# Kernel optimization log

Hardware: AMD Instinct MI355X
Metric: run time of the kernel (lower is better)

## Reference

```python
import math
import jax, jax.numpy as jnp
from jax import lax

D_MODEL = 1024
BATCH = 16
SEQ = 256
DEPTH = 2
DEC_BATCH = 4
DEC_SEQ = 2048
PAST_LEN = 512

GRID_W = 64
N_EVEN = (DEPTH + 1) // 2
N_ODD = DEPTH // 2
MLSTM_HEADS = 4
MLSTM_WIDTH = D_MODEL // 2
MLSTM_HD = MLSTM_WIDTH // MLSTM_HEADS
MLSTM_CHUNK = 64
HYENA_WIDTH = D_MODEL // 2
N_BANDS = 16
FILTER_EMB = 2 * N_BANDS + 1
FILTER_HIDDEN = 64
DECAY_FAST = 0.3
DECAY_SLOW = 1.5
DECAY_TARGET = 1e-2
NA_HEADS = 16
NA_HD = D_MODEL // NA_HEADS
NA_KH = 8
NA_KW = 16
Q_BLOCK = 128
FF = 2816
CONV_W = 3
EPS = 1e-6
IN_AB = 4 * MLSTM_WIDTH + 4 * MLSTM_HEADS + 3 * HYENA_WIDTH


F32 = jnp.float32


def rmsnorm(x, g):
    x32 = x.astype(F32)
    y = x32 * lax.rsqrt(jnp.mean(x32 * x32, axis=-1, keepdims=True) + EPS)
    return (y * g.astype(F32)).astype(x.dtype)


def dwconv3(x, w):
    xp = jnp.pad(x, ((0, 0), (1, 1), (0, 0)))
    return xp[:, :-2] * w[0] + xp[:, 1:-1] * w[1] + xp[:, 2:] * w[2]


def adaln(cvec, w, b):
    mod = jax.nn.silu(cvec) @ w + b
    return jnp.split(mod[:, None, :], 6, axis=-1)


def mlstm_chunked(q, k, v, ig, lf, C0, n0, m0):
    B, H, L, d = q.shape
    nc = L // MLSTM_CHUNK

    def to_chunks(t):
        return jnp.moveaxis(t.reshape((B, H, nc, MLSTM_CHUNK) + t.shape[3:]), 2, 0)

    lower = jnp.tril(jnp.ones((MLSTM_CHUNK, MLSTM_CHUNK), dtype=bool))

    def step(carry, xs):
        C, n, m = carry
        qc, kc, vc, ic, fc = xs
        b = jnp.cumsum(fc, axis=-1)
        dmat = jnp.where(lower, b[..., :, None] - b[..., None, :] + ic[..., None, :], -jnp.inf)
        m_inter = b + m[..., None]
        m_t = jnp.maximum(m_inter, jnp.max(dmat, axis=-1))
        s = jnp.exp(dmat - m_t[..., None]) * jnp.einsum('bhtd,bhsd->bhts', qc, kc)
        sc = jnp.exp(m_inter - m_t)
        num = sc[..., None] * jnp.einsum('bhtd,bhde->bhte', qc, C) + jnp.einsum('bhts,bhse->bhte', s, vc)
        den = sc * jnp.einsum('bhtd,bhd->bht', qc, n) + jnp.sum(s, axis=-1)
        hc = num / jnp.maximum(jnp.abs(den), jnp.exp(-m_t))[..., None]
        b_end = b[..., -1]
        to_end = b_end[..., None] - b + ic
        m_new = jnp.maximum(b_end + m, jnp.max(to_end, axis=-1))
        w = jnp.exp(to_end - m_new[..., None])
        decay = jnp.exp(b_end + m - m_new)
        C_new = decay[..., None, None] * C + jnp.einsum('bhs,bhsd,bhse->bhde', w, kc, vc)
        n_new = decay[..., None] * n + jnp.einsum('bhs,bhsd->bhd', w, kc)
        return (C_new, n_new, m_new), hc

    xs = (to_chunks(q), to_chunks(k), to_chunks(v), to_chunks(ig), to_chunks(lf))
    (C, n, m), hs = lax.scan(step, (C0, n0, m0), xs)
    return jnp.moveaxis(hs, 0, 2).reshape(B, H, L, d), (C, n, m)


def mlstm_bidir(q, k, v, gates, state0):
    B, L, _ = q.shape

    def heads(t):
        return t.astype(F32).reshape(B, L, MLSTM_HEADS, MLSTM_HD).transpose(0, 2, 1, 3)

    qh, kh, vh = heads(q), heads(k) * (MLSTM_HD ** -0.5), heads(v)
    g = gates.astype(F32).transpose(0, 2, 1)
    i_f, f_f, i_b, f_b = jnp.split(g, 4, axis=1)
    C0, n0, m0 = state0[0].astype(F32), state0[1].astype(F32), state0[2].astype(F32)
    h_f, (Cf, nf, mf) = mlstm_chunked(qh, kh, vh, i_f, jax.nn.log_sigmoid(f_f), C0[:, 0], n0[:, 0], m0[:, 0])

    def flip(t):
        return jnp.flip(t, axis=2)

    h_b, (Cb, nb, mb) = mlstm_chunked(flip(qh), flip(kh), flip(vh), flip(i_b), flip(jax.nn.log_sigmoid(f_b)),
                                      C0[:, 1], n0[:, 1], m0[:, 1])
    h = h_f + flip(h_b)
    state = (jnp.stack([Cf, Cb], axis=1), jnp.stack([nf, nb], axis=1), jnp.stack([mf, mb], axis=1))
    return h, state


def hyena_filters(L, w1, b1, w2, b2, w3, freq):
    t = jnp.linspace(0.0, 1.0, L, dtype=F32)[:, None]
    wpos = 2.0 * math.pi * jnp.arange(L, dtype=F32)[:, None] / L
    bands = jnp.linspace(1e-4, N_BANDS - 1, N_BANDS, dtype=F32)[None, :]
    z = jnp.concatenate([t, jnp.cos(bands * wpos), -jnp.sin(bands * wpos)], axis=-1)
    fr = freq.astype(F32)
    hdn = jnp.sin(fr * (z @ w1.astype(F32) + b1.astype(F32)))
    hdn = jnp.sin(fr * (hdn @ w2.astype(F32) + b2.astype(F32)))
    filt = hdn @ w3.astype(F32)
    max_decay = math.log(DECAY_TARGET) / DECAY_FAST
    min_decay = math.log(DECAY_TARGET) / DECAY_SLOW
    deltas = jnp.abs(jnp.linspace(min_decay, max_decay, HYENA_WIDTH, dtype=F32))
    decay = jnp.exp(-t * jnp.concatenate([deltas, deltas])[None, :])
    filt = filt * decay
    return filt[:, :HYENA_WIDTH], filt[:, HYENA_WIDTH:]


def long_conv_bidir(u, h_past, h_future):
    B, L, C = u.shape
    two_sided = jnp.concatenate([h_past, jnp.zeros((1, C), F32), h_future[1:][::-1]], axis=0)
    U = jnp.fft.rfft(u, n=2 * L, axis=1)
    K = jnp.fft.rfft(two_sided, axis=0)
    return jnp.fft.irfft(U * K[None], n=2 * L, axis=1)[:, :L]


def mixer_ab(h, state0, w_in, b_gates, w_conv_qk, g_head, w_conv_hy, w_f1, b_f1, w_f2, b_f2, w_f3, freq,
             hy_bias, w_out):
    B, L, _ = h.shape
    MW = MLSTM_WIDTH
    proj = h @ w_in
    qk_raw = proj[..., :2 * MW]
    v_m = proj[..., 2 * MW:3 * MW]
    o_pre = proj[..., 3 * MW:4 * MW]
    gates = proj[..., 4 * MW:4 * MW + 4 * MLSTM_HEADS] + b_gates
    hy = proj[..., 4 * MW + 4 * MLSTM_HEADS:]
    qk = jax.nn.silu(dwconv3(qk_raw, w_conv_qk))
    hm, state = mlstm_bidir(qk[..., :MW], qk[..., MW:], v_m, gates, state0)
    hm = hm * lax.rsqrt(jnp.mean(hm * hm, axis=-1, keepdims=True) + EPS)
    hm = hm.transpose(0, 2, 1, 3).reshape(B, L, MW) * g_head.astype(F32)
    y_m = (hm * jax.nn.sigmoid(o_pre.astype(F32))).astype(h.dtype)
    hy = dwconv3(hy, w_conv_hy)
    v_h, x1, x2 = jnp.split(hy, 3, axis=-1)
    u = (x1 * v_h).astype(F32)
    h_past, h_future = hyena_filters(L, w_f1, b_f1, w_f2, b_f2, w_f3, freq)
    y_h = x2.astype(F32) * (long_conv_bidir(u, h_past, h_future) + hy_bias.astype(F32) * u)
    out = jnp.concatenate([y_m, y_h.astype(h.dtype)], axis=-1) @ w_out
    return out, (state[0].astype(h.dtype), state[1].astype(h.dtype), state[2].astype(h.dtype))


def na_heads(t):
    B, L, _ = t.shape
    return t.reshape(B, L, NA_HEADS, NA_HD).transpose(0, 2, 1, 3)


def dense_attention(q, k, v):
    B, H, L, d = q.shape
    nb = L // Q_BLOCK
    qb = jnp.moveaxis(q.reshape(B, H, nb, Q_BLOCK, d), 2, 0)

    def block(qi):
        s = jnp.einsum('bhqd,bhkd->bhqk', qi, k).astype(F32) * (d ** -0.5)
        p = jax.nn.softmax(s, axis=-1)
        return jnp.einsum('bhqk,bhkd->bhqd', p.astype(v.dtype), v)

    o = lax.map(block, qb)
    return jnp.moveaxis(o, 0, 2).reshape(B, H, L, d)


def mixer_c_context(h, w_in, w_out):
    B, L, _ = h.shape
    q, k, v = jnp.split(h @ w_in, 3, axis=-1)
    q, k, v = na_heads(q), na_heads(k), na_heads(v)
    o = dense_attention(q, k, v)
    return o.transpose(0, 2, 1, 3).reshape(B, L, D_MODEL) @ w_out, k, v


def na_attention(q, k, v, k_ctx, v_ctx, rpb):
    B, H, L, d = q.shape
    R = L // GRID_W
    kh = min(NA_KH, R)
    rows = jnp.arange(R)
    cols = jnp.arange(GRID_W)
    r_start = jnp.clip(rows - kh // 2, 0, R - kh)
    key_rows = r_start[:, None] + jnp.arange(kh)[None, :]
    c_start = jnp.clip(cols - NA_KW // 2, 0, GRID_W - NA_KW)
    col_mask = (cols[None, :] >= c_start[:, None]) & (cols[None, :] < c_start[:, None] + NA_KW)
    qg = q.reshape(B, H, R, GRID_W, d) * (d ** -0.5)
    kg = k.reshape(B, H, R, GRID_W, d)[:, :, key_rows]
    vg = v.reshape(B, H, R, GRID_W, d)[:, :, key_rows]
    s_loc = jnp.einsum('bhrqd,bhrjwd->bhrqjw', qg, kg).astype(F32)
    idx_r = key_rows - rows[:, None] + (NA_KH - 1)
    idx_c = jnp.clip(cols[None, :] - cols[:, None] + (NA_KW - 1), 0, 2 * NA_KW - 2)
    bias = rpb[:, idx_r[:, None, :, None], idx_c[None, :, None, :]]
    s_loc = jnp.where(col_mask[:, None, :], s_loc + bias.astype(F32)[None], -jnp.inf)
    s_ctx = jnp.einsum('bhrqd,bhnd->bhrqn', qg, k_ctx).astype(F32)
    n_loc = kh * GRID_W
    s = jnp.concatenate([s_loc.reshape(B, H, R, GRID_W, n_loc), s_ctx], axis=-1)
    p = jax.nn.softmax(s, axis=-1).astype(v.dtype)
    p_loc = p[..., :n_loc].reshape(B, H, R, GRID_W, kh, GRID_W)
    p_ctx = p[..., n_loc:]
    o = jnp.einsum('bhrqjw,bhrjwd->bhrqd', p_loc, vg) + jnp.einsum('bhrqn,bhnd->bhrqd', p_ctx, v_ctx)
    return o.reshape(B, H, L, d)


def mixer_c_latent(h, k_ctx, v_ctx, w_in, rpb, w_out):
    B, L, _ = h.shape
    q, k, v = jnp.split(h @ w_in, 3, axis=-1)
    o = na_attention(na_heads(q), na_heads(k), na_heads(v), k_ctx, v_ctx, rpb)
    return o.transpose(0, 2, 1, 3).reshape(B, L, D_MODEL) @ w_out


def conv_ffn(h, w_up, w_conv, w_down):
    a, g = jnp.split(h @ w_up, 2, axis=-1)
    return (jax.nn.gelu(dwconv3(a, w_conv)) * g) @ w_down


def setup_inputs(seed: int = 0) -> dict:
    key = jax.random.key(seed)
    ks = jax.random.split(key, 40)

    def nrm(i, shape, scale):
        return jax.random.normal(ks[i], shape, F32) * scale

    D = D_MODEL
    H = MLSTM_HEADS
    gate_noise = nrm(10, (N_EVEN, 4, H), 0.1)
    f_bias = jnp.linspace(3.0, 6.0, H, dtype=F32)[None, :]
    b_gates = jnp.concatenate([gate_noise[:, 0], gate_noise[:, 1] + f_bias,
                               gate_noise[:, 2], gate_noise[:, 3] + f_bias], axis=-1)
    return {
        'x_prompt': nrm(0, (BATCH, SEQ, D), 1.0),
# ... rest of the reference not shown
```

## Files before the change

### kernel.hip

```cpp
#include <hip/hip_runtime.h>
#include <cstdio>
#include <cstdint>
namespace pg8 {
#define PG8_LAS __attribute__((address_space(3)))
typedef unsigned short bf16_t;
typedef short bf16x8 __attribute__((ext_vector_type(8)));
typedef float f32x4 __attribute__((ext_vector_type(4)));
typedef unsigned u32x4 __attribute__((ext_vector_type(4)));
constexpr int BM = 256, BK = 64, HALF = 128, HTB = HALF * BK * 2  , STAGE_BYTES = 8 * HTB, NXCD = 8, WGM = 8;

__host__ __device__ __forceinline__ int lds_byte(int r, int c) { const int st = (r >> 4) * 2 + (c >> 5), rr = r & 15, cc = c & 31, ob = rr * 64 + cc * 2; return st * 1024 + (ob ^ (((ob >> 9) & 1) << 5)); }
__host__ __device__ __forceinline__ void stage_rc(int b, int& R, int& C) { const int st = b / 1024, sb = b % 1024, swz = sb ^ (((sb >> 9) & 1) << 5); R = (st >> 1) * 16 + swz / 64; C = (st & 1) * 32 + (swz % 64) / 2; }
__host__ __device__ __forceinline__ int perm32(int rho) { const int n = rho >> 4, i = rho & 15; return 8 * (i >> 2) + 4 * n + (i & 3); }

struct Unit { int pm, pn; };
struct Gemm { const bf16_t* A; const bf16_t* Bt; int M, N, K; };

struct StaticOrder {
    int nM, nN, nwg, G, c;
    __host__ __device__ void init(int M, int N, int G_, int c_) { nM = M / BM; nN = N / BM; nwg = nM * nN; G = G_; c = c_; }
    __host__ __device__ bool next(int i, Unit& u) const {
        const long L = (long)i * G + c; if (L >= nwg) return false;
        int wgid = (int)L; { const int q = nwg / NXCD, r = nwg % NXCD, xcd = wgid % NXCD, off = wgid / NXCD; wgid = (xcd < r ? xcd * (q + 1) : r * (q + 1) + (xcd - r) * q) + off; }
        const int nig = WGM * nN, gid = wgid / nig, fm = gid * WGM, gsz = (nM - fm) < WGM ? (nM - fm) : WGM;
// ... 388 lines not shown
        } else {
            XB_SPIN(xb_ld(&bar[XB_XGEN(b.x)]) == gen, bar);
            __builtin_amdgcn_fence(__ATOMIC_ACQUIRE, "agent");
            asm volatile("s_waitcnt vmcnt(0)" ::: "memory");
        }
    }
    __syncthreads();
}

struct Args { const float* in[33]; float* out; unsigned char* ws; int ph_lo, ph_hi; };
enum { I_XP = 0, I_XS, I_STC, I_STN, I_STM, I_CK, I_CV, I_C, I_CCTX, I_WADA, I_BADA, I_GMIX, I_GFFN, I_GFIN, I_WINAB, I_BGATES, I_WCQK, I_GMLSTM, I_WCHY,
       I_WF1, I_BF1, I_WF2, I_BF2, I_WF3, I_FREQ, I_HYB, I_WOUTAB, I_WINC, I_RPB, I_WOUTC, I_WUP, I_WCFFN, I_WDOWN };

DI void row_seq(int row, int& base, int& L) { if (row < MPR) { base = row & ~255; L = 256; } else { base = MPR + ((row - MPR) & ~2047); L = 2048; } }
DI int row_vec(int row) { return row < MPR ? 4 : ((row - MPR) >> 11); }
template <bool FFN_PERM = false> DI void p0_transpose_tile(const float* W, int K, int N, int Npad, bf16* WT, LAS float* T, int item, int tid) {
    const int nblk = Npad / 256, kb = item / nblk, nb = item % nblk, k0 = 64 * kb, n0 = 256 * nb;
    __syncthreads();
    { const int col = n0 + (tid & 63) * 4; const bool ok = col < N; const float* src = W + (size_t)k0 * N + col;
      f32x4 v[8];
#pragma unroll
      for (int i = 0; i < 8; ++i) { const int kk = i * 8 + (tid >> 6); v[i] = ok ? *(const f32x4*)(src + (size_t)kk * N) : (f32x4){0.f, 0.f, 0.f, 0.f}; }
#pragma unroll
      for (int i = 0; i < 8; ++i) { const int kk = i * 8 + (tid >> 6); *(LAS f32x4*)(T + kk * 260 + (tid & 63) * 4) = v[i]; } }
    __syncthreads();
#pragma unroll
    for (int j = 0; j < 4; ++j) { const int n = tid & 255, kg = (tid >> 8) + 2 * j; const LAS float* p = T + (8 * kg) * 260 + n;
        u32x4 o; o.x = pk2(p[0], p[260]); o.y = pk2(p[520], p[780]); o.z = pk2(p[1040], p[1300]); o.w = pk2(p[1560], p[1820]);
        int dr = n0 + n;
        if (FFN_PERM) { const int gsel = dr >= 2816, c = gsel ? dr - 2816 : dr; dr = (c >> 7) * 256 + gsel * 128 + (c & 127); }
        *(u32x4*)(WT + (size_t)dr * K + k0 + 8 * kg) = o; }
}
DI void p0_filter_stage1(const Args& a, int L, int p0, int gcol0, float* H2, LAS float* T, int tid, int lane, int wave) {
    const float* b1 = a.in[I_BF1]; const float* b2 = a.in[I_BF2]; const float* fr = a.in[I_FREQ];
    LAS float* w1s = T; LAS float* w2s = T + 2112; LAS float* hs = T + 2112 + 4096;
    __syncthreads();
    for (int i = tid; i < 2112; i += NTHR) w1s[i] = a.in[I_WF1][i];
    for (int i = tid; i < 4096; i += NTHR) w2s[i] = a.in[I_WF2][i];
    __syncthreads();
    const int p = p0 + lane; const float tpos = (float)p / (float)(L - 1), wrev = (float)p / (float)L;
    float z[33]; z[0] = tpos;
#pragma unroll
    for (int k = 0; k < 16; ++k) { const float band = 1e-4f + (float)k * ((15.0f - 1e-4f) / 15.0f); const float rv = band * wrev; const float ph = 6.283185307179586f * (rv - floorf(rv));
        z[1 + k] = __cosf(ph); z[17 + k] = -__sinf(ph); }
#pragma unroll
    for (int jj = 0; jj < 8; ++jj) { const int j = 8 * wave + jj; float t = b1[j];
#pragma unroll
        for (int i = 0; i < 33; ++i) t += z[i] * w1s[i * 64 + j];
        hs[j * 64 + lane] = sinf(fr[j] * t); }
    __syncthreads();
    float acc[8];
#pragma unroll
    for (int jj = 0; jj < 8; ++jj) acc[jj] = b2[8 * wave + jj];
#pragma unroll 8
    for (int i = 0; i < 64; ++i) { const float hv = hs[i * 64 + lane]; const LAS float* wr = w2s + i * 64 + 8 * wave;
#pragma unroll
        for (int jj = 0; jj < 8; ++jj) acc[jj] += hv * wr[jj]; }
#pragma unroll
    for (int jj = 0; jj < 8; ++jj) { const int j = 8 * wave + jj; H2[(size_t)j * 2304 + gcol0 + lane] = sinf(fr[j] * acc[jj]); }
}
DI void p1_filter_stage2(const Args& a, int L, int p0, int gcol0, int cb, const float* H2, bf16* R, LAS float* w3t, int lane) {
    const float* w3 = a.in[I_WF3];
    const int p = p0 + lane; const float tpos = (float)p / (float)(L - 1);
    float h2[64];
#pragma unroll
    for (int i = 0; i < 64; ++i) h2[i] = H2[(size_t)i * 2304 + gcol0 + lane];
#pragma unroll
    for (int r = 0; r < 16; ++r) { const int i = (lane >> 4) + 4 * r; w3t[(lane & 15) * 64 + i] = w3[i * 1024 + cb * 16 + (lane & 15)]; }
    LDS_WAIT(); asm volatile("" ::: "memory");
    const float mind = -3.0701134573f, maxd = -15.3505672866f;
#pragma unroll 2
    for (int cc = 0; cc < 16; ++cc) { const int c = cb * 16 + cc, c5 = c & 511; float t0 = 0.f, t1 = 0.f, t2 = 0.f, t3 = 0.f;
#pragma unroll
        for (int q = 0; q < 16; ++q) { const f32x4 w = *(const LAS f32x4*)(w3t + cc * 64 + 4 * q); t0 += h2[4 * q] * w[0]; t1 += h2[4 * q + 1] * w[1]; t2 += h2[4 * q + 2] * w[2]; t3 += h2[4 * q + 3] * w[3]; }
        const float delta = fabsf(mind + (float)c5 * ((maxd - mind) / 511.0f)); const float v = ((t0 + t1) + (t2 + t3)) * __expf(-tpos * delta);
        const bf16 vb = (bf16)(pk2(v, 0.f) & 0xffffu);
        if (c < 512) { R[(size_t)c * (2 * L) + (L - p)] = vb; if (p == 0) R[(size_t)c * (2 * L)] = 0; }
        else if (p >= 1) R[(size_t)c5 * (2 * L) + (L + p)] = vb; }
    LDS_WAIT(); asm volatile("" ::: "memory");
}
DI void bg_convert(const Args& a, LAS unsigned char* lds, int set, int widx, int nw, int tid) {
    unsigned char* ws = a.ws; LAS float* T = (LAS float*)lds;
    constexpr int I2 = 16 * 12, I3 = 16 * 4, I4 = 16 * 22, I5 = 44 * 4;
    if (set == 0) { for (int r = widx; r < I4 + I5; r += nw) {
            if (r < I4) p0_transpose_tile<true>(a.in[I_WUP], 1024, 5632, 5632, (bf16*)(ws + WS_WUP), T, r, tid);
            else p0_transpose_tile(a.in[I_WDOWN], 2816, 1024, 1024, (bf16*)(ws + WS_WDN), T, r - I4, tid); } }
    else { for (int r0 = widx; r0 < I2 + I3 + I4 + I5; r0 += nw) { int r = r0;
            if (r < I2) { p0_transpose_tile(a.in[I_WINC], 1024, 3072, 3072, (bf16*)(ws + WS_WC), T, r, tid); continue; } r -= I2;
            if (r < I3) { p0_transpose_tile(a.in[I_WOUTC], 1024, 1024, 1024, (bf16*)(ws + WS_WOC), T, r, tid); continue; } r -= I3;
            if (r < I4) { p0_transpose_tile<true>(a.in[I_WUP] + (size_t)1024 * 5632, 1024, 5632, 5632, (bf16*)(ws + WS_WUP) + (size_t)5632 * 1024, T, r, tid); continue; } r -= I4;
            p0_transpose_tile(a.in[I_WDOWN] + (size_t)2816 * 1024, 2816, 1024, 1024, (bf16*)(ws + WS_WDN) + (size_t)1024 * 2816, T, r, tid); } }
    __syncthreads();
}
DI void ph_prologue(const Args& a, LAS unsigned char* lds, int tid, int lane, int wave, int bid, int G) {
    unsigned char* ws = a.ws;
    constexpr int NF1 = 36, NA = 192, I0 = 16 * 15, I1 = 16 * 4, NT = I0 + I1;
    LAS float* T = (LAS float*)lds;
#ifndef MK_P0A
#define MK_P0A 1
#define MK_P0T 1
#define MK_P0F 1
#endif
    for (int rep_ = 0; rep_ < (MK_P0A > MK_P0T ? (MK_P0A > MK_P0F ? MK_P0A : MK_P0F) : (MK_P0T > MK_P0F ? MK_P0T : MK_P0F)); ++rep_)
    for (int it0 = bid; it0 < NF1 + NA + NT; it0 += G) {
        if (it0 < NF1) { if (rep_ < MK_P0F) p0_filter_stage1(a, it0 < 32 ? 2048 : 256, it0 < 32 ? 64 * it0 : 64 * (it0 - 32), 64 * it0, (float*)(ws + WS_H2), T, tid, lane, wave); continue; }
        const int it = it0 - NF1;
        if (it < NA ? rep_ >= MK_P0A : rep_ >= MK_P0T) continue;
        if (it < NA) {
            const int l = it / 96, rem = it % 96, cb = rem >> 5, ks = rem & 31;
            __syncthreads();
            if (tid < 160) { const int v = tid >> 5, k = tid & 31; const float cv = v < 4 ? a.in[I_C][v * 1024 + ks * 32 + k] : a.in[I_CCTX][ks * 32 + k]; T[tid] = silu_f(cv); }
            __syncthreads();
            const int col = cb * 2048 + tid * 4; const float* w = a.in[I_WADA] + ((size_t)(l * 1024 + ks * 32)) * 6144 + col;
            f32x4 a0 = {0.f, 0.f, 0.f, 0.f}, a1 = a0, a2 = a0, a3 = a0, a4 = a0;
#pragma unroll 16
            for (int k = 0; k < 32; ++k) { const f32x4 wv = *(const f32x4*)(w + (size_t)k * 6144); a0 += wv * T[k]; a1 += wv * T[32 + k]; a2 += wv * T[64 + k]; a3 += wv * T[96 + k]; a4 += wv * T[128 + k]; }
            float* o = (float*)(ws + WS_MODP) + ((size_t)((ks * 2 + l) * 5)) * 6144 + col;
            *(f32x4*)o = a0; *(f32x4*)(o + 6144) = a1; *(f32x4*)(o + 2 * 6144) = a2; *(f32x4*)(o + 3 * 6144) = a3; *(f32x4*)(o + 4 * 6144) = a4;
            continue;
        }
        int r = it - NA;
        if (r < I0) { p0_transpose_tile(a.in[I_WINAB], 1024, 3600, 3840, (bf16*)(ws + WS_WAB), T, r, tid); continue; } r -= I0;
        p0_transpose_tile(a.in[I_WOUTAB], 1024, 1024, 1024, (bf16*)(ws + WS_WOAB), T, r, tid);
    }
    __syncthreads();
    { const int gt = bid * NTHR + tid, NGT = G * NTHR;
      for (int i = gt; i < 2 * 262144; i += NGT) { const int which = i >= 262144, j = which ? i - 262144 : i;
        const float* src = a.in[which ? I_CV : I_CK] + (size_t)j * 8; bf16* dst = (bf16*)(ws + (which ? WS_CV : WS_CK)) + (size_t)j * 8;
        const f32x4 x0 = *(const f32x4*)src, x1 = *(const f32x4*)(src + 4);
        u32x4 o; o.x = pk2(x0[0], x0[1]); o.y = pk2(x0[2], x0[3]); o.z = pk2(x1[0], x1[1]); o.w = pk2(x1[2], x1[3]); *(u32x4*)dst = o; } }
}
DI void ph_modf_norm0(const Args& a, LAS unsigned char* lds, int tid, int lane, int wave, int bid, int G) {
    const float* modP = (const float*)(a.ws + WS_MODP); float* modF = (float*)(a.ws + WS_MODF); const float* bada = a.in[I_BADA];
    for (int i = bid * NTHR + tid; i < 2 * 5 * 6144; i += G * NTHR) { const int l = i / 30720, rem = i % 30720, v = rem / 6144, col = rem % 6144;
        float s = bada[l * 6144 + col];
#pragma unroll 8
        for (int ks = 0; ks < 32; ++ks) s += modP[((size_t)((ks * 2 + l) * 5 + v)) * 6144 + col];
        modF[i] = s; }
    const int rpw = (M + G - 1) / G, r0 = rpw * bid, r1 = (r0 + rpw < M) ? r0 + rpw : M;
    LAS float* shs = (LAS float*)lds;
    for (int v = 0; v < 5; ++v) {
        const bool need = r0 < r1 && (v == 4 ? (r0 < MPR) : (r1 > MPR && ((r0 > MPR ? r0 : MPR) - MPR) >> 11 <= v && v <= ((r1 - 1 - MPR) >> 11)));
        if (!need) continue;
        { const int i = tid; const int ch = i >> 8, c4 = (i & 255) * 4;
            f32x4 s = *(const f32x4*)(bada + ch * 1024 + c4);
#pragma unroll 8
            for (int ks = 0; ks < 32; ++ks) s += *(const f32x4*)(modP + ((size_t)((ks * 2 + 0) * 5 + v)) * 6144 + ch * 1024 + c4);
            *(LAS f32x4*)(shs + (v * 2 + ch) * 1024 + c4) = s; }
    }
    const int NGW = G * NWAVES;
    for (int it = wave * G + bid; it < 2304; it += NGW) { const int pg = it >> 6, cb = it & 63;
        p1_filter_stage2(a, pg < 32 ? 2048 : 256, pg < 32 ? 64 * pg : 64 * (pg - 32), 64 * pg, cb, (const float*)(a.ws + WS_H2), (bf16*)(a.ws + (pg < 32 ? WS_R2048 : WS_R256)), (LAS float*)(lds + 65536 + wave * 4096), lane); }
    __syncthreads();
    { const float* xsB = a.in[I_XS] - (size_t)MPR * D; const float* gvec = a.in[I_GMIX]; bf16* hbuf = (bf16*)(a.ws + WS_H);
        for (int row = r0 + wave; row < r1; row += NWAVES) {
            const float* xr = (row < MPR ? a.in[I_XP] : xsB) + (size_t)row * D; const int slot = row_vec(row);
            f32x4 x[4]; float ss = 0.f;
#pragma unroll
            for (int j = 0; j < 4; ++j) { x[j] = *(const f32x4*)(xr + 4 * lane + 256 * j); ss += (x[j][0] * x[j][0] + x[j][1] * x[j][1]) + (x[j][2] * x[j][2] + x[j][3] * x[j][3]); }
            const float rstd = rsqrtf(wave_sum(ss) * (1.f / D) + EPS);
#pragma unroll
            for (int j = 0; j < 4; ++j) { const int col = 4 * lane + 256 * j; const f32x4 g = *(const f32x4*)(gvec + col), sh = *(const LAS f32x4*)(shs + (slot * 2 + 0) * 1024 + col), sc = *(const LAS f32x4*)(shs + (slot * 2 + 1) * 1024 + col);
                const f32x4 y = x[j] * rstd * g * (sc + 1.f) + sh; u32x2 o; o.x = pk2(y[0], y[1]); o.y = pk2(y[2], y[3]); *(u32x2*)(hbuf + (size_t)row * D + col) = o; }
        }
    }
}
DI void ph_norm(const float* xA, const float* xB, const bf16* delta, float* xout, const float* gvec, const float* mod5  , int chS, int chC, bf16* hbuf, int gw, int NGW, int lane) {
    for (int row0 = gw; row0 < M; row0 += 2 * NGW) {
        f32x4 x[2][4]; u32x2 dq[2][4];
#pragma unroll
        for (int r = 0; r < 2; ++r) { const int row = row0 + r * NGW; if (row < M) { const float* xr = (row < MPR ? xA : xB) + (size_t)row * D;
#pragma unroll
            for (int j = 0; j < 4; ++j) { x[r][j] = *(const f32x4*)(xr + 4 * lane + 256 * j); if (delta) dq[r][j] = *(const u32x2*)(delta + (size_t)row * D + 4 * lane + 256 * j); } } }
#pragma unroll
        for (int r = 0; r < 2; ++r) { const int row = row0 + r * NGW; if (row < M) { const int v = row_vec(row);
            const float* shp = mod5 + (size_t)v * 6144 + chS * 1024; const float* scp = mod5 + (size_t)v * 6144 + chC * 1024; float ss = 0.f;
            if (delta) {
#pragma unroll
                for (int j = 0; j < 4; ++j) { x[r][j][0] += __uint_as_float(dq[r][j].x << 16); x[r][j][1] += __uint_as_float(dq[r][j].x & 0xffff0000u); x[r][j][2] += __uint_as_float(dq[r][j].y << 16); x[r][j][3] += __uint_as_float(dq[r][j].y & 0xffff0000u);
                    *(f32x4*)(xout + (size_t)row * D + 4 * lane + 256 * j) = x[r][j]; } }
#pragma unroll
            for (int j = 0; j < 4; ++j) ss += (x[r][j][0] * x[r][j][0] + x[r][j][1] * x[r][j][1]) + (x[r][j][2] * x[r][j][2] + x[r][j][3] * x[r][j][3]);
            const float rstd = rsqrtf(wave_sum(ss) * (1.f / D) + EPS);
#pragma unroll
            for (int j = 0; j < 4; ++j) { const int col = 4 * lane + 256 * j; const f32x4 g = *(const f32x4*)(gvec + col), sh = *(const f32x4*)(shp + col), sc = *(const f32x4*)(scp + col);
                const f32x4 y = x[r][j] * rstd * g * (sc + 1.f) + sh; u32x2 o; o.x = pk2(y[0], y[1]); o.y = pk2(y[2], y[3]); *(u32x2*)(hbuf + (size_t)row * D + col) = o; } } }
    }
}
DI void ph_final_norm(float* out, const bf16* delta, const float* gvec, int gw, int NGW, int lane) {
    for (int row0 = gw; row0 < M; row0 += 2 * NGW) {
        f32x4 x[2][4]; u32x2 dq[2][4];
#pragma unroll
        for (int r = 0; r < 2; ++r) { const int row = row0 + r * NGW; if (row < M) {
#pragma unroll
            for (int j = 0; j < 4; ++j) { x[r][j] = *(const f32x4*)(out + (size_t)row * D + 4 * lane + 256 * j); dq[r][j] = *(const u32x2*)(delta + (size_t)row * D + 4 * lane + 256 * j); } } }
#pragma unroll
        for (int r = 0; r < 2; ++r) { const int row = row0 + r * NGW; if (row < M) { float ss = 0.f;
#pragma unroll
            for (int j = 0; j < 4; ++j) { x[r][j][0] += __uint_as_float(dq[r][j].x << 16); x[r][j][1] += __uint_as_float(dq[r][j].x & 0xffff0000u); x[r][j][2] += __uint_as_float(dq[r][j].y << 16); x[r][j][3] += __uint_as_float(dq[r][j].y & 0xffff0000u);
// ... 334 lines not shown
            for (int r = 0; r < 16; ++r) { const int d = 32 * db + (r & 3) + 8 * (r >> 2) + 4 * hh, e = 32 * (eb0 + j) + lt; oc[d * 128 + e] = C[j][r]; }
        if (tid < 128) a.out[OFF_N + ((size_t)((seq * 2 + dir) * 4 + h)) * 128 + tid] = nacc;
        if (tid == 0) a.out[OFF_MM + (seq * 2 + dir) * 4 + h] = bL + ML;
    } else {
        const size_t u = ((size_t)(((seq - 16) * 2 + dir) * 4 + h)) * 8 + blk;
        bf16* og = (bf16*)(a.out + OFF_K + (size_t)M * 512) + u * 16384;
#pragma unroll
        for (int j = 0; j < 2; ++j)
#pragma unroll
            for (int r = 0; r < 16; ++r) { const int d = 32 * db + (r & 3) + 8 * (r >> 2) + 4 * hh, e = 32 * (eb0 + j) + lt; og[d * 128 + e] = (bf16)(pk2(C[j][r], 0.f) & 0xffffu); }
        if (tid < 128) ((float*)(ws + WS_NS))[u * 128 + tid] = nacc;
    }
    __syncthreads();
}
constexpr int HY_CP = 8224;
constexpr int HY_UB = 65792, HY_XB = 90624;
DI u32x4 ld16_or0(const bf16* p, bool ok) { u32x4 z = {0u, 0u, 0u, 0u}; return ok ? *(const u32x4*)p : z; }
DI void hy_build_copies(LAS unsigned char* lds, const bf16* R, int RL, int tid) {
    const int nch = RL / 8;
    for (int mch = tid; mch <= nch; mch += NTHR) {
        const u32x4 lo = ld16_or0(R + 8 * (mch - 1), mch >= 1), hi = ld16_or0(R + 8 * mch, mch < nch);
        const unsigned W[8] = {lo.x, lo.y, lo.z, lo.w, hi.x, hi.y, hi.z, hi.w};
#pragma unroll
        for (int sg = 0; sg < 8; ++sg) { u32x4 o;
            if ((sg & 1) == 0) { o.x = W[sg / 2]; o.y = W[sg / 2 + 1]; o.z = W[sg / 2 + 2]; o.w = W[sg / 2 + 3]; }
            else { const int q = (sg - 1) / 2; o.x = __builtin_amdgcn_alignbit(W[q + 1], W[q], 16); o.y = __builtin_amdgcn_alignbit(W[q + 2], W[q + 1], 16);
                   o.z = __builtin_amdgcn_alignbit(W[q + 3], W[q + 2], 16); o.w = __builtin_amdgcn_alignbit(W[q + 4], W[q + 3], 16); }
            *(LAS u32x4*)(lds + sg * HY_CP + 16 * mch) = o; }
    }
}
DI f32x16 hy_mfma_loop(LAS unsigned char* lds, unsigned abase, unsigned bbase, int dlo, int dhi) {
    f32x16 acc;
#pragma unroll
    for (int r = 0; r < 16; ++r) acc[r] = 0.f;
#pragma unroll 2
    for (int dl = dlo; dl <= dhi; ++dl) { const int off = -64 * dl;
        const bf16x8 a0 = *(const LAS bf16x8*)(lds + abase + off), b0 = *(const LAS bf16x8*)(lds + bbase + off);
        const bf16x8 a1 = *(const LAS bf16x8*)(lds + abase + off + 32), b1 = *(const LAS bf16x8*)(lds + bbase + off + 32);
        acc = MFMA32(a0, b0, acc); acc = MFMA32(a1, b1, acc); }
    return acc;
}
DI void hyena_channel(const Args& a, LAS unsigned char* lds, int c, int tid, int lane, int wave) {
    unsigned char* ws = a.ws;
    const bf16* UT = (const bf16*)(ws + WS_UT) + (size_t)c * M; const bf16* X2T = (const bf16*)(ws + WS_X2T) + (size_t)c * M;
    bf16* ycat = (bf16*)(ws + WS_H) + 512 + c; const float hb = a.in[I_HYB][c];
    const int lt = lane & 31, hh = lane >> 5, sg = (8 - (lt & 7)) & 7, i8 = (lt + 7) & ~7;
    LAS bf16* Ub = (LAS bf16*)(lds + HY_UB); LAS bf16* Xb = (LAS bf16*)(lds + HY_XB);
    __syncthreads();
    for (int i = tid; i < 24832 / 16; i += NTHR) *(LAS u32x4*)(lds + HY_UB + 16 * i) = (u32x4){0u, 0u, 0u, 0u};
    hy_build_copies(lds, (const bf16*)(ws + WS_R2048) + (size_t)c * 4096, 4096, tid);
    __syncthreads();
    for (int i = tid; i < 1024; i += NTHR) { const int b = i >> 8, mch = i & 255; const size_t g = (size_t)MPR + b * 2048 + 8 * mch;
        *(LAS u32x4*)(Ub + b * 2568 + 256 + 8 * mch) = *(const u32x4*)(UT + g); *(LAS u32x4*)(Xb + b * 2568 + 256 + 8 * mch) = *(const u32x4*)(X2T + g); }
    __syncthreads();
    { const int bq = lt & 3, Ib = 8 * wave + (lt >> 2);
      const unsigned abase = sg * HY_CP + 2 * (2048 + 8 + 8 * hh - i8), bbase = HY_UB + 2 * (bq * 2568 + 256 + 32 * Ib + 8 * hh);
      const f32x16 acc = hy_mfma_loop(lds, abase, bbase, 8 * wave - 63, 8 * wave + 7);
#pragma unroll
      for (int r = 0; r < 16; ++r) { int t = 32 * Ib + (r & 3) + 8 * (r >> 2) + 4 * hh; asm volatile("" : "+v"(t));
          const float u = bf2f(Ub[bq * 2568 + 256 + t]), x2 = bf2f(Xb[bq * 2568 + 256 + t]);
          const float y = x2 * (acc[r] + hb * u); ycat[(size_t)(MPR + bq * 2048 + t) * 1024] = (bf16)(pk2(y, 0.f) & 0xffffu); } }
    __syncthreads();
    for (int i = tid; i < 24832 / 16; i += NTHR) *(LAS u32x4*)(lds + HY_UB + 16 * i) = (u32x4){0u, 0u, 0u, 0u};
    hy_build_copies(lds, (const bf16*)(ws + WS_R256) + (size_t)c * 512, 512, tid);
    __syncthreads();
    { const int sq = tid >> 5, mch = tid & 31; const size_t g = (size_t)sq * 256 + 8 * mch;
      *(LAS u32x4*)(Ub + sq * 776 + 256 + 8 * mch) = *(const u32x4*)(UT + g); *(LAS u32x4*)(Xb + sq * 776 + 256 + 8 * mch) = *(const u32x4*)(X2T + g); }
    __syncthreads();
    if (wave < 4) { const int bq = 4 * wave + (lt & 3), Ib = lt >> 2;
      const unsigned abase = sg * HY_CP + 2 * (256 + 8 + 8 * hh - i8), bbase = HY_UB + 2 * (bq * 776 + 256 + 32 * Ib + 8 * hh);
      const f32x16 acc = hy_mfma_loop(lds, abase, bbase, -7, 7);
#pragma unroll
      for (int r = 0; r < 16; ++r) { int t = 32 * Ib + (r & 3) + 8 * (r >> 2) + 4 * hh; asm volatile("" : "+v"(t));
          const float u = bf2f(Ub[bq * 776 + 256 + t]), x2 = bf2f(Xb[bq * 776 + 256 + t]);
          const float y = x2 * (acc[r] + hb * u); ycat[(size_t)(bq * 256 + t) * 1024] = (bf16)(pk2(y, 0.f) & 0xffffu); } }
    __syncthreads();
}
#ifndef MK_MB_S
#define MK_MB_S 1
#define MK_MB_P 1
#define MK_MA_H 1
#define MK_MA_S 1
#endif
DI void ph_mixers_a(const Args& a, LAS unsigned char* lds, int tid, int lane, int wave, int bid, int G) {
    if (G == 256) { const int c0 = 64 * (bid & 7) + 2 * (bid >> 3); for (int rp = 0; rp < MK_MA_H; ++rp) { hyena_channel(a, lds, c0, tid, lane, wave); hyena_channel(a, lds, c0 + 1, tid, lane, wave); } }
    else for (int c = bid; c < 512; c += G) hyena_channel(a, lds, c, tid, lane, wave);
    for (int it = bid; it < 384; it += G) { const bool smp = it < 256; const int rr = smp ? it : it - 256;
        for (int rp = 0; rp < MK_MA_S; ++rp)
        mlstm_state_unit(a, lds, smp ? 16 + (rr >> 6) : (rr >> 3), smp ? (rr >> 4) & 3 : (rr >> 1) & 3, smp ? (rr >> 3) & 1 : rr & 1, smp ? rr & 7 : 0, tid, lane, wave); }
}
DI void ph_mixers_b(const Args& a, LAS unsigned char* lds, int tid, int lane, int wave, int bid, int G) {
    if (G > 192) { if (bid >= 192) bg_convert(a, lds, 1, bid - 192, G - 192, tid); } else bg_convert(a, lds, 1, bid, G, tid);
    for (int it = bid; it < 192; it += G) { const bool smp = it < 128; const int rr = smp ? it : it - 128;
        for (int rp = 0; rp < (smp ? MK_MB_S : MK_MB_P); ++rp)
        mlstm_unit(a, lds, smp ? 16 + (rr >> 5) : (rr >> 2), smp ? (rr >> 3) & 3 : rr & 3, smp ? rr & 7 : 0, tid, lane, wave); }
}
DI void attn_unit(const Args& a, LAS unsigned char* lds, int kind, int b, int h, int blk, int tid, int lane, int wave) {
    unsigned char* ws = a.ws;
    const bf16* Q1 = (const bf16*)(ws + WS_Q1); const bf16* K1 = (const bf16*)(ws + WS_K1); const bf16* V1 = (const bf16*)(ws + WS_V1);
    const bf16* CK = (const bf16*)(ws + WS_CK); const bf16* CV = (const bf16*)(ws + WS_CV);
    bf16* obuf = (bf16*)(ws + WS_H);
    LAS bf16* Kst = (LAS bf16*)lds;
    LAS bf16* Vst = (LAS bf16*)(lds + 9216);
    LAS float* rpbs = (LAS float*)(lds + 18432);
    asm volatile("" : "+v"(lane), "+v"(tid));
    const int lt = lane & 31, hh = lane >> 5;
    int qrow, r = 0, qc = 0, nctx, nloc, kr_lo = 0, rs = 0, cs = 0;
    if (kind == 0) { qrow = b * 256 + 32 * wave + lt; nctx = 0; nloc = 4; }
    else { const int r0 = 4 * blk; r = r0 + (wave >> 1); qc = 32 * (wave & 1) + lt; qrow = MPR + b * 2048 + r * 64 + qc; nctx = 8;
        const int lo = r0 - 4 < 0 ? 0 : (r0 - 4 > 24 ? 24 : r0 - 4); const int r3 = r0 + 3 - 4; const int hi = (r3 < 0 ? 0 : (r3 > 24 ? 24 : r3)) + 7;
        kr_lo = lo; nloc = hi - lo + 1; rs = r - 4 < 0 ? 0 : (r - 4 > 24 ? 24 : r - 4); cs = qc - 8 < 0 ? 0 : (qc - 8 > 48 ? 48 : qc - 8);
        __syncthreads();
        if (tid < 465) rpbs[tid] = a.in[I_RPB][h * 465 + tid] * 1.4426950408889634f;
    }
    int icol[2][16]; unsigned okm[2] = {0u, 0u};
#pragma unroll
    for (int sub = 0; sub < 2; ++sub)
#pragma unroll
        for (int q = 0; q < 16; ++q) { const int kc = 32 * sub + (q & 3) + 8 * (q >> 2) + 4 * hh; int ic = kc - qc + 15; ic = ic < 0 ? 0 : (ic > 30 ? 30 : ic);
            icol[sub][q] = ic; okm[sub] |= ((kc >= cs) && (kc < cs + 16)) ? (1u << q) : 0u; }
    bf16x8 Qf[4];
#pragma unroll
    for (int i = 0; i < 4; ++i) Qf[i] = *(const bf16x8*)(Q1 + (size_t)qrow * 1024 + h * 64 + 16 * i + 8 * hh);
    f32x16 O[2];
#pragma unroll
    for (int eb = 0; eb < 2; ++eb)
#pragma unroll
        for (int q = 0; q < 16; ++q) O[eb][q] = 0.f;
    float mrun = -INFINITY, lrun = 0.f;
    const int kkey = tid >> 3, kch = tid & 7, vkey = tid & 63, vch = tid >> 6;
    u32x4 kreg, vreg;
#define ATT_SRC(st_, ksrc_, vsrc_, ld_) do { const bool ic_ = (st_) < nctx; const int kr_ = kr_lo + ((st_) - nctx); \
        if (ic_) { ksrc_ = CK + ((size_t)((b * 16 + h) * 512 + 64 * (st_))) * 64; vsrc_ = CV + ((size_t)((b * 16 + h) * 512 + 64 * (st_))) * 64; ld_ = 64; } \
        else if (kind == 0) { const size_t row0 = (size_t)b * 256 + 64 * (st_); ksrc_ = K1 + row0 * 1024 + h * 64; vsrc_ = V1 + row0 * 1024 + h * 64; ld_ = 1024; } \
        else { const size_t row0 = (size_t)MPR + b * 2048 + kr_ * 64; ksrc_ = K1 + row0 * 1024 + h * 64; vsrc_ = V1 + row0 * 1024 + h * 64; ld_ = 1024; } } while (0)
    { const bf16* ksrc; const bf16* vsrc; size_t ld; ATT_SRC(0, ksrc, vsrc, ld);
      kreg = *(const u32x4*)(ksrc + (size_t)kkey * ld + kch * 8); vreg = *(const u32x4*)(vsrc + (size_t)vkey * ld + vch * 8); }
#pragma unroll 1
    for (int st = 0; st < nctx + nloc; ++st) {
        const bool isctx = st < nctx; const int kr = kr_lo + (st - nctx);
        __syncthreads();
        *(LAS u32x4*)(Kst + kkey * 72 + kch * 8) = kreg;
        { LAS bf16* d = Vst + (vch * 8) * 72 + vkey;
          d[0] = (bf16)(vreg.x & 0xffffu); d[72] = (bf16)(vreg.x >> 16); d[144] = (bf16)(vreg.y & 0xffffu); d[216] = (bf16)(vreg.y >> 16);
          d[288] = (bf16)(vreg.z & 0xffffu); d[360] = (bf16)(vreg.z >> 16); d[432] = (bf16)(vreg.w & 0xffffu); d[504] = (bf16)(vreg.w >> 16); }
        if (st + 1 < nctx + nloc) { const bf16* ksrc; const bf16* vsrc; size_t ld; ATT_SRC(st + 1, ksrc, vsrc, ld);
            kreg = *(const u32x4*)(ksrc + (size_t)kkey * ld + kch * 8); vreg = *(const u32x4*)(vsrc + (size_t)vkey * ld + vch * 8); }
        __syncthreads();
        const bool active = (kind == 0) || isctx || (kr >= rs && kr < rs + 8);
        if (active) {
#pragma unroll
            for (int sub = 0; sub < 2; ++sub) {
                f32x16 S;
#pragma unroll
                for (int q = 0; q < 16; ++q) S[q] = 0.f;
#pragma unroll
                for (int i = 0; i < 4; ++i) { const bf16x8 kf = *(const LAS bf16x8*)(Kst + (32 * sub + lt) * 72 + 16 * i + 8 * hh); S = MFMA32(kf, Qf[i], S); }
                if (kind == 1 && !isctx) {
                    const LAS float* rb = rpbs + (kr - r + 7) * 31;
                    float bv[16];
#pragma unroll
                    for (int q = 0; q < 16; ++q) bv[q] = rb[icol[sub][q]];
#pragma unroll
                    for (int q = 0; q < 16; ++q) S[q] = ((okm[sub] >> q) & 1u) ? S[q] + bv[q] : -INFINITY;
                }
                float mx = fmaxf(fmaxf(fmaxf(S[0], S[1]), fmaxf(S[2], S[3])), fmaxf(fmaxf(S[4], S[5]), fmaxf(S[6], S[7])));
                mx = fmaxf(mx, fmaxf(fmaxf(fmaxf(S[8], S[9]), fmaxf(S[10], S[11])), fmaxf(fmaxf(S[12], S[13]), fmaxf(S[14], S[15]))));
                mx = fmaxf(mx, __shfl_xor(mx, 32));
                if (!__all(mx <= mrun + 8.f)) { const float mnew = fmaxf(mrun, mx); const float alpha = exp2_f(mrun - mnew);
                    lrun *= alpha; mrun = mnew;
#pragma unroll
                    for (int eb = 0; eb < 2; ++eb)
#pragma unroll
                        for (int q = 0; q < 16; ++q) O[eb][q] *= alpha; }
                float ps = 0.f;
#pragma unroll
                for (int q = 0; q < 16; ++q) { const float p = exp2_f(S[q] - mrun); S[q] = p; ps += p; }
                lrun += ps;
                const bf16x8 P0 = pack_frag(S, 0), P1 = pack_frag(S, 1);
#pragma unroll
                for (int eb = 0; eb < 2; ++eb) {
                    O[eb] = MFMA32(ld_vfrag(Vst, 32 * eb + lt, 32 * sub + 4 * hh), P0, O[eb]);
                    O[eb] = MFMA32(ld_vfrag(Vst, 32 * eb + lt, 32 * sub + 16 + 4 * hh), P1, O[eb]); }
            }
        }
    }
    const float inv = 1.f / (lrun + __shfl_xor(lrun, 32));
    bf16* op = obuf + (size_t)qrow * 1024 + h * 64;
#pragma unroll
    for (int eb = 0; eb < 2; ++eb)
#pragma unroll
        for (int g = 0; g < 4; ++g) { u32x2 w; w.x = pk2(O[eb][4 * g] * inv, O[eb][4 * g + 1] * inv); w.y = pk2(O[eb][4 * g + 2] * inv, O[eb][4 * g + 3] * inv);
            *(u32x2*)(op + 32 * eb + 8 * g + 4 * hh) = w; }
    __syncthreads();
#undef ATT_SRC
}
#ifndef MK_AT_N
#define MK_AT_N 1
#define MK_AT_C 1
#endif
DI void ph_attention(const Args& a, LAS unsigned char* lds, int tid, int lane, int wave, int bid, int G) {
    for (int it = bid; it < 768; it += G) {
        if (it < 512) { for (int rp = 0; rp < MK_AT_N; ++rp) attn_unit(a, lds, 1, it >> 7, (it >> 3) & 15, it & 7, tid, lane, wave); }
        else { const int r = it - 512; for (int rp = 0; rp < MK_AT_C; ++rp) attn_unit(a, lds, 0, r >> 4, r & 15, 0, tid, lane, wave); }
    }
}
__global__ void __launch_bounds__(NTHR, 2) mk_fwd(Args a) {
    extern __shared__ __attribute__((aligned(16))) unsigned char lds_raw[];
    LAS unsigned char* lds = (LAS unsigned char*)lds_raw;
    const int tid = threadIdx.x, lane = tid & 63, wave = __builtin_amdgcn_readfirstlane(tid >> 6), bid = blockIdx.x, G = gridDim.x;
    const int gw = bid * NWAVES + wave, NGW = G * NWAVES;
    unsigned char* ws = a.ws;
    for (int u = tid; u < (LDS_BYTES - LDSCTL_OFF) / 4; u += NTHR) ((LAS unsigned*)(lds + LDSCTL_OFF))[u] = 0u;
    __syncthreads();
    XcdBarrier bar; bar.bar = (unsigned*)(ws + WS_CTL) + CW_BAR; bar.x = 0; bar.st = nullptr;
    const bool multi = (a.ph_hi - a.ph_lo) > 1;
    if (multi) bar = xcd_barrier_post((unsigned*)(ws + WS_CTL) + CW_BAR, (volatile LAS unsigned*)(lds + MISC_OFF) + 8);
    float* out = a.out;
    float* modF = (float*)(ws + WS_MODF);
    bf16* hbuf = (bf16*)(ws + WS_H);
    bf16* dlt = (bf16*)(ws + WS_DL);
    const float* xsB = a.in[I_XS] - (size_t)MPR * D;
    const int lo = a.ph_lo, hi = a.ph_hi;
#ifndef MK_ONLY
#define MK_ONLY -1
#endif
#define IN(k) ((MK_ONLY < 0 || MK_ONLY == (k)) && lo <= (k) && (k) < hi)
#define SEAM(k) do { if ((k) + 1 < hi) xcd_barrier(bar); } while (0)
#ifndef MK_REPMASK
#define MK_REPMASK 0u
#endif
#define MK_REP(k) (((MK_REPMASK >> (k)) & 1u) ? 2 : 1)
#define PH(k, ...) if (IN(k)) { if (MK_REP(k) == 2) { __VA_ARGS__ xcd_barrier(bar); } { __VA_ARGS__ } SEAM(k); }
#define GEMM_UP(l) do { pg8::Gemm g{hbuf, (const bf16*)(ws + WS_WUP) + (size_t)(l) * 5632 * 1024, M, 2 * FF, D}; pg8::StaticOrder S; S.init(M, 2 * FF, G, bid); \
            pg8::EpiFfn E{(bf16*)(ws + WS_FG), a.in[I_WCFFN] + (size_t)(l) * 3 * FF, (float*)(ws + WS_ABND), (float*)(ws + WS_GBND), (LAS float*)(lds + XCH_OFF)}; \
            pg8::gemm_phase<pg8::EpiFfn, pg8::StaticOrder, true, true>(lds, g, S, E); } while (0)
#define GEMM_DOWN(l) do { pg8::Gemm g{(const bf16*)(ws + WS_FG), (const bf16*)(ws + WS_WDN) + (size_t)(l) * 1024 * FF, M, D, FF}; pg8::StaticOrder S; S.init(M, D, G, bid); \
            pg8::EpiDelta E{dlt, modF + (size_t)(l) * 5 * 6144 + 5 * 1024}; \
            pg8::gemm_phase<pg8::EpiDelta, pg8::StaticOrder, true, true>(lds, g, S, E); } while (0)
    PH(0, ph_prologue(a, lds, tid, lane, wave, bid, G);)
    PH(1, ph_modf_norm0(a, lds, tid, lane, wave, bid, G);)
    PH(2, pg8::Gemm g{hbuf, (const bf16*)(ws + WS_WAB), M, NPROJ, D}; pg8::StaticOrder S; S.init(M, NPROJ, G, bid);
            pg8::EpiProj E{(bf16*)(ws + WS_PROJ), NPROJ, (float*)(ws + WS_GATES), 8};
            pg8::gemm_phase<pg8::EpiProj, pg8::StaticOrder, true, true>(lds, g, S, E);)
    PH(3, ph_e1(a, lds, tid, gw, NGW, lane, wave, bid, G);)
    PH(4, ph_mixers_a(a, lds, tid, lane, wave, bid, G);)
    PH(5, ph_mixers_b(a, lds, tid, lane, wave, bid, G);)
    PH(6, pg8::Gemm g{hbuf, (const bf16*)(ws + WS_WOAB), M, D, D}; pg8::StaticOrder S; S.init(M, D, G, bid);
            pg8::EpiDelta E{dlt, modF + 2 * 1024};
            pg8::gemm_phase<pg8::EpiDelta, pg8::StaticOrder, true, true>(lds, g, S, E);)
    PH(7, ph_norm(a.in[I_XP], xsB, dlt, out, a.in[I_GFFN], modF, 3, 4, hbuf, gw, NGW, lane);)
    PH(8, GEMM_UP(0);)
    PH(9, ph_ffn_fix(a, 0, tid, bid, G);)
    PH(10, GEMM_DOWN(0);)
    PH(11, ph_norm(out, out, dlt, out, a.in[I_GMIX] + D, modF + 5 * 6144, 0, 1, hbuf, gw, NGW, lane);)
    PH(12, pg8::Gemm g{hbuf, (const bf16*)(ws + WS_WC), M, 3 * D, D}; pg8::StaticOrder S; S.init(M, 3 * D, G, bid);
            pg8::EpiQKV E{(bf16*)(ws + WS_Q1), (size_t)(WS_K1 - WS_Q1) / 2, out + OFF_K, (size_t)(OFF_V - OFF_K)};
            pg8::gemm_phase<pg8::EpiQKV, pg8::StaticOrder, true, true>(lds, g, S, E);)
    PH(13, ph_attention(a, lds, tid, lane, wave, bid, G);)
    PH(14, pg8::Gemm g{hbuf, (const bf16*)(ws + WS_WOC), M, D, D}; pg8::StaticOrder S; S.init(M, D, G, bid);
            pg8::EpiDelta E{dlt, modF + 5 * 6144 + 2 * 1024};
            pg8::gemm_phase<pg8::EpiDelta, pg8::StaticOrder, true, true>(lds, g, S, E);)
    PH(15, ph_norm(out, out, dlt, out, a.in[I_GFFN] + D, modF + 5 * 6144, 3, 4, hbuf, gw, NGW, lane);)
    PH(16, GEMM_UP(1);)
    PH(17, ph_ffn_fix(a, 1, tid, bid, G);)
    PH(18, GEMM_DOWN(1);)
    PH(19, ph_final_norm(out, dlt, a.in[I_GFIN], gw, NGW, lane);)
#undef IN
#undef SEAM
}
}

extern "C" void kernel_launch(void* const* d_in, const int* in_sizes, int n_in, void* d_out, int out_size, void* d_ws, size_t ws_size, hipStream_t stream) {
    using namespace mk;
    static int grid = 0;
    if (grid == 0) {
        if (n_in != 33 || out_size != 23085184 || ws_size < WS_END) { fprintf(stderr, "kernel_launch: unexpected shapes: n_in %d out %d ws %zu\n", n_in, out_size, ws_size); grid = -1; return; }
        int dev = 0, cus = 0, per_cu = 0;
        if (hipGetDevice(&dev) != hipSuccess || hipDeviceGetAttribute(&cus, hipDeviceAttributeMultiprocessorCount, dev) != hipSuccess) { grid = -1; return; }
        if (hipFuncSetAttribute((const void*)mk_fwd, hipFuncAttributeMaxDynamicSharedMemorySize, LDS_BYTES) != hipSuccess) { fprintf(stderr, "kernel_launch: hipFuncSetAttribute failed\n"); grid = -1; return; }
        if (hipOccupancyMaxActiveBlocksPerMultiprocessor(&per_cu, (const void*)mk_fwd, NTHR, LDS_BYTES) != hipSuccess || per_cu < 1) { fprintf(stderr, "kernel_launch: occupancy query says %d\n", per_cu); per_cu = 1; }
        (void)hipGetLastError();
        grid = cus;
    }
    if (grid < 0) return;
    if (hipMemsetAsync((char*)d_ws + WS_CTL, 0, CTL_ZERO_BYTES, stream) != hipSuccess) return;
    Args a{};
    for (int i = 0; i < 33; ++i) a.in[i] = (const float*)d_in[i];
    a.out = (float*)d_out; a.ws = (unsigned char*)d_ws;
#if MK_ONE_LAUNCH
    a.ph_lo = 0; a.ph_hi = NPHASES;
    { void* args[] = {&a};
      hipError_t e = hipLaunchCooperativeKernel((const void*)mk_fwd, dim3(grid), dim3(NTHR), args, LDS_BYTES, stream);
      if (e != hipSuccess) fprintf(stderr, "kernel_launch: cooperative launch failed: %s (grid %d)\n", hipGetErrorString(e), grid); }
#else
    for (int ph = 0; ph < NPHASES; ++ph) { a.ph_lo = ph; a.ph_hi = ph + 1; hipLaunchKernelGGL(mk_fwd, dim3(grid), dim3(NTHR), LDS_BYTES, stream, a); }
#endif
}
```

Measured before the change: 1.228 ms.

## Rebalance Hyena channels across mixer phases and hide weight transposes in GEMM tails

Splits the Hyena channel work between mixer phases A and B, so workgroups idle in phase B now run half the channels. The weight-transpose (bg_convert) work that used to run there is split into four sets and moved into the idle workgroups left over after the out-projection, FFN-down and QKV GEMMs. Also batches the adaLN weight loads in the prologue into groups of 16 and swaps a 32-lane shuffle for permlane32_swap in the attention softmax max. The aim is to fill load-imbalance bubbles in the persistent kernel. The risk is that the new placements create longer critical paths or extra contention in those phases.

```diff
diff --git a/kernel.hip b/kernel.hip
--- a/kernel.hip
+++ b/kernel.hip
@@ -494,14 +494,14 @@
 DI void bg_convert(const Args& a, LAS unsigned char* lds, int set, int widx, int nw, int tid) {
     unsigned char* ws = a.ws; LAS float* T = (LAS float*)lds;
     constexpr int I2 = 16 * 12, I3 = 16 * 4, I4 = 16 * 22, I5 = 44 * 4;
-    if (set == 0) { for (int r = widx; r < I4 + I5; r += nw) {
-            if (r < I4) p0_transpose_tile<true>(a.in[I_WUP], 1024, 5632, 5632, (bf16*)(ws + WS_WUP), T, r, tid);
-            else p0_transpose_tile(a.in[I_WDOWN], 2816, 1024, 1024, (bf16*)(ws + WS_WDN), T, r - I4, tid); } }
-    else { for (int r0 = widx; r0 < I2 + I3 + I4 + I5; r0 += nw) { int r = r0;
-            if (r < I2) { p0_transpose_tile(a.in[I_WINC], 1024, 3072, 3072, (bf16*)(ws + WS_WC), T, r, tid); continue; } r -= I2;
-            if (r < I3) { p0_transpose_tile(a.in[I_WOUTC], 1024, 1024, 1024, (bf16*)(ws + WS_WOC), T, r, tid); continue; } r -= I3;
-            if (r < I4) { p0_transpose_tile<true>(a.in[I_WUP] + (size_t)1024 * 5632, 1024, 5632, 5632, (bf16*)(ws + WS_WUP) + (size_t)5632 * 1024, T, r, tid); continue; } r -= I4;
-            p0_transpose_tile(a.in[I_WDOWN] + (size_t)2816 * 1024, 2816, 1024, 1024, (bf16*)(ws + WS_WDN) + (size_t)1024 * 2816, T, r, tid); } }
+    if (set == 0) { for (int r = widx; r < I4; r += nw) p0_transpose_tile<true>(a.in[I_WUP], 1024, 5632, 5632, (bf16*)(ws + WS_WUP), T, r, tid); }
+    else if (set == 1) { for (int r = widx; r < I5; r += nw) p0_transpose_tile(a.in[I_WDOWN], 2816, 1024, 1024, (bf16*)(ws + WS_WDN), T, r, tid); }
+    else if (set == 2) { for (int r = widx; r < I2 + I3; r += nw) {
+            if (r < I2) p0_transpose_tile(a.in[I_WINC], 1024, 3072, 3072, (bf16*)(ws + WS_WC), T, r, tid);
+            else p0_transpose_tile(a.in[I_WOUTC], 1024, 1024, 1024, (bf16*)(ws + WS_WOC), T, r - I2, tid); } }
+    else { for (int r = widx; r < I4 + I5; r += nw) {
+            if (r < I4) p0_transpose_tile<true>(a.in[I_WUP] + (size_t)1024 * 5632, 1024, 5632, 5632, (bf16*)(ws + WS_WUP) + (size_t)5632 * 1024, T, r, tid);
+            else p0_transpose_tile(a.in[I_WDOWN] + (size_t)2816 * 1024, 2816, 1024, 1024, (bf16*)(ws + WS_WDN) + (size_t)1024 * 2816, T, r - I4, tid); } }
     __syncthreads();
 }
 DI void ph_prologue(const Args& a, LAS unsigned char* lds, int tid, int lane, int wave, int bid, int G) {
@@ -525,8 +525,12 @@
             __syncthreads();
             const int col = cb * 2048 + tid * 4; const float* w = a.in[I_WADA] + ((size_t)(l * 1024 + ks * 32)) * 6144 + col;
             f32x4 a0 = {0.f, 0.f, 0.f, 0.f}, a1 = a0, a2 = a0, a3 = a0, a4 = a0;
-#pragma unroll 16
-            for (int k = 0; k < 32; ++k) { const f32x4 wv = *(const f32x4*)(w + (size_t)k * 6144); a0 += wv * T[k]; a1 += wv * T[32 + k]; a2 += wv * T[64 + k]; a3 += wv * T[96 + k]; a4 += wv * T[128 + k]; }
+#pragma unroll
+            for (int kb = 0; kb < 2; ++kb) { f32x4 wv[16];
+#pragma unroll
+                for (int k = 0; k < 16; ++k) wv[k] = *(const f32x4*)(w + (size_t)(16 * kb + k) * 6144);
+#pragma unroll
+                for (int k = 0; k < 16; ++k) { const int kk = 16 * kb + k; a0 += wv[k] * T[kk]; a1 += wv[k] * T[32 + kk]; a2 += wv[k] * T[64 + kk]; a3 += wv[k] * T[96 + kk]; a4 += wv[k] * T[128 + kk]; } }
             float* o = (float*)(ws + WS_MODP) + ((size_t)((ks * 2 + l) * 5)) * 6144 + col;
             *(f32x4*)o = a0; *(f32x4*)(o + 6144) = a1; *(f32x4*)(o + 2 * 6144) = a2; *(f32x4*)(o + 3 * 6144) = a3; *(f32x4*)(o + 4 * 6144) = a4;
             continue;
@@ -1027,15 +1031,21 @@
 #define MK_MA_H 1
 #define MK_MA_S 1
 #endif
+constexpr int HY_A = 256;
+DI void hyena_range(const Args& a, LAS unsigned char* lds, int c_lo, int c_hi, int widx, int nw, int tid, int lane, int wave) {
+    if (c_hi - c_lo == 256 && nw % 64 == 0 && nw <= 256) { const int x = widx & 7, cnt = 256 / nw, c0 = c_lo + 64 * (x >> 1) + 32 * (x & 1) + (widx >> 3) * cnt;
+        for (int c = 0; c < cnt; ++c) hyena_channel(a, lds, c0 + c, tid, lane, wave); }
+    else for (int c = c_lo + widx; c < c_hi; c += nw) hyena_channel(a, lds, c, tid, lane, wave);
+}
 DI void ph_mixers_a(const Args& a, LAS unsigned char* lds, int tid, int lane, int wave, int bid, int G) {
-    if (G == 256) { const int c0 = 64 * (bid & 7) + 2 * (bid >> 3); for (int rp = 0; rp < MK_MA_H; ++rp) { hyena_channel(a, lds, c0, tid, lane, wave); hyena_channel(a, lds, c0 + 1, tid, lane, wave); } }
-    else for (int c = bid; c < 512; c += G) hyena_channel(a, lds, c, tid, lane, wave);
+    const int hyA = (G > 192) ? HY_A : 512;
+    for (int rp = 0; rp < MK_MA_H; ++rp) hyena_range(a, lds, 0, hyA, bid, G, tid, lane, wave);
     for (int it = bid; it < 384; it += G) { const bool smp = it < 256; const int rr = smp ? it : it - 256;
         for (int rp = 0; rp < MK_MA_S; ++rp)
         mlstm_state_unit(a, lds, smp ? 16 + (rr >> 6) : (rr >> 3), smp ? (rr >> 4) & 3 : (rr >> 1) & 3, smp ? (rr >> 3) & 1 : rr & 1, smp ? rr & 7 : 0, tid, lane, wave); }
 }
 DI void ph_mixers_b(const Args& a, LAS unsigned char* lds, int tid, int lane, int wave, int bid, int G) {
-    if (G > 192) { if (bid >= 192) bg_convert(a, lds, 1, bid - 192, G - 192, tid); } else bg_convert(a, lds, 1, bid, G, tid);
+    if (G > 192 && bid >= 192) hyena_range(a, lds, HY_A, 512, bid - 192, G - 192, tid, lane, wave);
     for (int it = bid; it < 192; it += G) { const bool smp = it < 128; const int rr = smp ? it : it - 128;
         for (int rp = 0; rp < (smp ? MK_MB_S : MK_MB_P); ++rp)
         mlstm_unit(a, lds, smp ? 16 + (rr >> 5) : (rr >> 2), smp ? (rr >> 3) & 3 : rr & 3, smp ? rr & 7 : 0, tid, lane, wave); }
@@ -1111,7 +1121,7 @@
                 }
                 float mx = fmaxf(fmaxf(fmaxf(S[0], S[1]), fmaxf(S[2], S[3])), fmaxf(fmaxf(S[4], S[5]), fmaxf(S[6], S[7])));
                 mx = fmaxf(mx, fmaxf(fmaxf(fmaxf(S[8], S[9]), fmaxf(S[10], S[11])), fmaxf(fmaxf(S[12], S[13]), fmaxf(S[14], S[15]))));
-                mx = fmaxf(mx, __shfl_xor(mx, 32));
+                { const auto sw_ = __builtin_amdgcn_permlane32_swap(__float_as_uint(mx), __float_as_uint(mx), false, false); mx = fmaxf(__uint_as_float(sw_[0]), __uint_as_float(sw_[1])); }
                 if (!__all(mx <= mrun + 8.f)) { const float mnew = fmaxf(mrun, mx); const float alpha = exp2_f(mrun - mnew);
                     lrun *= alpha; mrun = mnew;
 #pragma unroll
@@ -1193,15 +1203,17 @@
     PH(5, ph_mixers_b(a, lds, tid, lane, wave, bid, G);)
     PH(6, pg8::Gemm g{hbuf, (const bf16*)(ws + WS_WOAB), M, D, D}; pg8::StaticOrder S; S.init(M, D, G, bid);
             pg8::EpiDelta E{dlt, modF + 2 * 1024};
-            pg8::gemm_phase<pg8::EpiDelta, pg8::StaticOrder, true, true>(lds, g, S, E);)
+            pg8::gemm_phase<pg8::EpiDelta, pg8::StaticOrder, true, true>(lds, g, S, E);
+            { const int busy = (M / 256) * (D / 256); if (G > busy) { if (bid >= busy) bg_convert(a, lds, 1, bid - busy, G - busy, tid); } else bg_convert(a, lds, 1, bid, G, tid); })
     PH(7, ph_norm(a.in[I_XP], xsB, dlt, out, a.in[I_GFFN], modF, 3, 4, hbuf, gw, NGW, lane);)
     PH(8, GEMM_UP(0);)
     PH(9, ph_ffn_fix(a, 0, tid, bid, G);)
-    PH(10, GEMM_DOWN(0);)
+    PH(10, GEMM_DOWN(0); { const int busy = (M / 256) * (D / 256); if (G > busy) { if (bid >= busy) bg_convert(a, lds, 2, bid - busy, G - busy, tid); } else bg_convert(a, lds, 2, bid, G, tid); })
     PH(11, ph_norm(out, out, dlt, out, a.in[I_GMIX] + D, modF + 5 * 6144, 0, 1, hbuf, gw, NGW, lane);)
     PH(12, pg8::Gemm g{hbuf, (const bf16*)(ws + WS_WC), M, 3 * D, D}; pg8::StaticOrder S; S.init(M, 3 * D, G, bid);
             pg8::EpiQKV E{(bf16*)(ws + WS_Q1), (size_t)(WS_K1 - WS_Q1) / 2, out + OFF_K, (size_t)(OFF_V - OFF_K)};
-            pg8::gemm_phase<pg8::EpiQKV, pg8::StaticOrder, true, true>(lds, g, S, E);)
+            pg8::gemm_phase<pg8::EpiQKV, pg8::StaticOrder, true, true>(lds, g, S, E);
+            { const int nt_ = (M / 256) * (3 * D / 256), full = nt_ % G; if (full > 0 && full < G) { if (bid >= full) bg_convert(a, lds, 3, bid - full, G - full, tid); } else bg_convert(a, lds, 3, bid, G, tid); })
     PH(13, ph_attention(a, lds, tid, lane, wave, bid, G);)
     PH(14, pg8::Gemm g{hbuf, (const bf16*)(ws + WS_WOC), M, D, D}; pg8::StaticOrder S; S.init(M, D, G, bid);
             pg8::EpiDelta E{dlt, modF + 5 * 6144 + 2 * 1024};
```

Result: no change. 1.207 ms (-1.7%).
